# Performance work log

Measured on AMD Instinct MI355X. Metric: run time of the kernel, lower is better.

The kernel has to match this reference:

```python
"""One inference step (1 trunk layer) of a hybrid causal decoder with parallel head groups.

Layer (sandwich RMSNorm + adaLN conditioning on every sub-layer):
  mod = silu(c) @ w_ada + b_ada -> (shift1, scale1, gate1, shift2, scale2, gate2)
  h   = RMSNorm_pre_mix(x) * (1 + scale1) + shift1
  [v_pool | x_conv | B | C] = h @ w_in                         (single combined input projection)
  mixer A (multi-scale pooling, 4 channel groups, trailing windows 2/4/8/16):
      y_A = pool_scale * groupwise_linear(mean_window(v_pool) - v_pool)
  mixer B (short gated conv, 8 heads x 64 channels): y_B = B * dwconv3_causal(C * x_conv)
  x   = x + gate1 * RMSNorm_post_mix([y_A | y_B] @ w_out)     (single output projection)
  h2  = RMSNorm_pre_ffn(x) * (1 + scale2) + shift2
  u   = dwconv3_causal(h2 @ ffn_w_up);  [a | b] = u
  x   = x + gate2 * RMSNorm_post_ffn((silu(a) * b) @ ffn_w_down)

Inputs:
  x_prompt (BATCH, SEQ, D_MODEL), x_sample (DEC_BATCH, DEC_SEQ, D_MODEL)
  state_pool (DEPTH, DEC_BATCH, POOL_BUF, D_POOL)   last 15 pooling-mixer input rows
  state_conv (DEPTH, DEC_BATCH, CONV_W-1, D_CONV)   last 2 rows of C*x_conv
  state_ffn  (DEPTH, DEC_BATCH, CONV_W-1, 2*D_FF)   last 2 up-projected FFN rows
  c_prompt (BATCH, D_MODEL), c_sample (DEC_BATCH, D_MODEL), then per-layer weights (leading DEPTH axis).
Outputs (tuple):
  y_prompt (BATCH, SEQ, D_MODEL), y_sample (DEC_BATCH, DEC_SEQ, D_MODEL),
  new_pool_prompt (DEPTH, BATCH, POOL_BUF, D_POOL), new_conv_prompt (DEPTH, BATCH, CONV_W-1, D_CONV),
  new_ffn_prompt (DEPTH, BATCH, CONV_W-1, 2*D_FF),
  new_pool_sample (DEPTH, DEC_BATCH, POOL_BUF, D_POOL), new_conv_sample (DEPTH, DEC_BATCH, CONV_W-1, D_CONV),
  new_ffn_sample (DEPTH, DEC_BATCH, CONV_W-1, 2*D_FF)
"""
import jax, jax.numpy as jnp
from jax import lax

D_MODEL = 1024
BATCH = 8
SEQ = 2048
DEPTH = 1
DEC_BATCH = 128
DEC_SEQ = 4
PAST_LEN = 16384

D_MIX = D_MODEL
D_POOL = D_MIX // 2
D_CONV = D_MIX - D_POOL
POOL_WINDOWS = (2, 4, 8, 16)
N_POOL_GROUPS = len(POOL_WINDOWS)
POOL_GC = D_POOL // N_POOL_GROUPS
POOL_BUF = max(POOL_WINDOWS) - 1
CONV_W = 3
D_FF = 2816
D_IN_PROJ = D_POOL + 3 * D_CONV
RMS_EPS = 1e-6


def rmsnorm(x, g):
    xf = x.astype(jnp.float32)
    r = xf * lax.rsqrt(jnp.mean(xf * xf, axis=-1, keepdims=True) + RMS_EPS)
    return (r * g.astype(jnp.float32)).astype(x.dtype)


def causal_dwconv(p, w):
    T = p.shape[1] - (CONV_W - 1)
    out = p[:, 0:T] * w[0]
    for k in range(1, CONV_W):
        out = out + p[:, k:k + T] * w[k]
    return out


def pool_mixer(p, pos0, pool_w, pool_scale):
    T = p.shape[1] - POOL_BUF
    pf = p.astype(jnp.float32)
    cs = jnp.concatenate([jnp.zeros_like(pf[:, :1]), jnp.cumsum(pf, axis=1)], axis=1)
    cur = pf[:, POOL_BUF:]
    t = jnp.arange(T, dtype=jnp.int32)
    outs = []
    for g, w in enumerate(POOL_WINDOWS):
        sl = slice(g * POOL_GC, (g + 1) * POOL_GC)
        s = cs[:, POOL_BUF + 1:POOL_BUF + 1 + T, sl] - cs[:, POOL_BUF + 1 - w:POOL_BUF + 1 - w + T, sl]
        cnt = jnp.minimum(w, pos0 + t + 1).astype(jnp.float32)[None, :, None]
        outs.append(s / cnt - cur[..., sl])
    d = jnp.stack(outs, axis=2).astype(p.dtype)
    y = jnp.einsum('btgc,gcd->btgd', d, pool_w)
    return y.reshape(y.shape[0], T, D_POOL) * pool_scale


def trunk_layer(x, c, pool_buf, conv_buf, ffn_buf, pos0, w_ada, b_ada, g_pre_mix, g_post_mix,
                g_pre_ffn, g_post_ffn, w_in, pool_w, pool_scale, conv_w, w_out,
                ffn_w_up, ffn_conv_w, ffn_w_down):
    mod = (jax.nn.silu(c) @ w_ada + b_ada)[:, None, :]
    sh1, sc1, gt1, sh2, sc2, gt2 = jnp.split(mod, 6, axis=-1)
    h = rmsnorm(x, g_pre_mix) * (1 + sc1) + sh1
    proj = h @ w_in
    v_pool, x_conv, gate_b, gate_c = jnp.split(
        proj, [D_POOL, D_POOL + D_CONV, D_POOL + 2 * D_CONV], axis=-1)
    pool_in = jnp.concatenate([pool_buf, v_pool], axis=1)
    y_pool = pool_mixer(pool_in, pos0, pool_w, pool_scale)
    conv_in = jnp.concatenate([conv_buf, gate_c * x_conv], axis=1)
    y_conv = gate_b * causal_dwconv(conv_in, conv_w)
    mix = jnp.concatenate([y_pool, y_conv], axis=-1) @ w_out
    x = x + gt1 * rmsnorm(mix, g_post_mix)
    h2 = rmsnorm(x, g_pre_ffn) * (1 + sc2) + sh2
    up = h2 @ ffn_w_up
    ffn_in = jnp.concatenate([ffn_buf, up], axis=1)
    a, b = jnp.split(causal_dwconv(ffn_in, ffn_conv_w), 2, axis=-1)
    f = (jax.nn.silu(a) * b) @ ffn_w_down
    x = x + gt2 * rmsnorm(f, g_post_ffn)
    return x, pool_in[:, -POOL_BUF:], conv_in[:, -(CONV_W - 1):], ffn_in[:, -(CONV_W - 1):]


def setup_inputs(seed: int = 0) -> dict:
    key = jax.random.key(seed)
    ks = jax.random.split(key, 24)
    f32 = jnp.float32
    nrm = lambda k, s, sc: jax.random.normal(k, s, f32) * sc
    return {
        'x_prompt': nrm(ks[0], (BATCH, SEQ, D_MODEL), 1.0),
        'x_sample': nrm(ks[1], (DEC_BATCH, DEC_SEQ, D_MODEL), 1.0),
        'state_pool': nrm(ks[2], (DEPTH, DEC_BATCH, POOL_BUF, D_POOL), 1.0),
        'state_conv': nrm(ks[3], (DEPTH, DEC_BATCH, CONV_W - 1, D_CONV), 1.0),
        'state_ffn': nrm(ks[4], (DEPTH, DEC_BATCH, CONV_W - 1, 2 * D_FF), 1.0),
        'c_prompt': nrm(ks[5], (BATCH, D_MODEL), 1.0),
        'c_sample': nrm(ks[6], (DEC_BATCH, D_MODEL), 1.0),
        'w_ada': nrm(ks[7], (DEPTH, D_MODEL, 6 * D_MODEL), 0.02),
        'b_ada': nrm(ks[8], (DEPTH, 6 * D_MODEL), 0.02),
        'g_pre_mix': 1.0 + nrm(ks[9], (DEPTH, D_MODEL), 0.05),
        'g_post_mix': 1.0 + nrm(ks[10], (DEPTH, D_MODEL), 0.05),
        'g_pre_ffn': 1.0 + nrm(ks[11], (DEPTH, D_MODEL), 0.05),
        'g_post_ffn': 1.0 + nrm(ks[12], (DEPTH, D_MODEL), 0.05),
        'w_in': nrm(ks[13], (DEPTH, D_MODEL, D_IN_PROJ), D_MODEL ** -0.5),
        'pool_w': nrm(ks[14], (DEPTH, N_POOL_GROUPS, POOL_GC, POOL_GC), POOL_GC ** -0.5),
        'pool_scale': 1.0 + nrm(ks[15], (DEPTH, D_POOL), 0.1),
        'conv_w': nrm(ks[16], (DEPTH, CONV_W, D_CONV), CONV_W ** -0.5),
        'w_out': nrm(ks[17], (DEPTH, D_MIX, D_MODEL), D_MIX ** -0.5),
        'ffn_w_up': nrm(ks[18], (DEPTH, D_MODEL, 2 * D_FF), D_MODEL ** -0.5),
        'ffn_conv_w': nrm(ks[19], (DEPTH, CONV_W, 2 * D_FF), CONV_W ** -0.5),
        'ffn_w_down': nrm(ks[20], (DEPTH, D_FF, D_MODEL), D_FF ** -0.5),
    }


def reference(x_prompt, x_sample, state_pool, state_conv, state_ffn, c_prompt, c_sample,
              w_ada, b_ada, g_pre_mix, g_post_mix, g_pre_ffn, g_post_ffn, w_in, pool_w,
              pool_scale, conv_w, w_out, ffn_w_up, ffn_conv_w, ffn_w_down):
    xp, xs = x_prompt, x_sample
    npp, ncp, nfp, nps, ncs, nfs = [], [], [], [], [], []
    for l in range(DEPTH):
        wl = (w_ada[l], b_ada[l], g_pre_mix[l], g_post_mix[l], g_pre_ffn[l], g_post_ffn[l],
              w_in[l], pool_w[l], pool_scale[l], conv_w[l], w_out[l],
              ffn_w_up[l], ffn_conv_w[l], ffn_w_down[l])
        zp = jnp.zeros((xp.shape[0], POOL_BUF, D_POOL), xp.dtype)
        zc = jnp.zeros((xp.shape[0], CONV_W - 1, D_CONV), xp.dtype)
        zf = jnp.zeros((xp.shape[0], CONV_W - 1, 2 * D_FF), xp.dtype)
        xp, sp, sc, sf = trunk_layer(xp, c_prompt, zp, zc, zf, 0, *wl)
        npp.append(sp); ncp.append(sc); nfp.append(sf)
        xs, sp2, sc2, sf2 = trunk_layer(xs, c_sample, state_pool[l], state_conv[l], state_ffn[l],
                                        PAST_LEN, *wl)
        nps.append(sp2); ncs.append(sc2); nfs.append(sf2)
    return (xp, xs, jnp.stack(npp), jnp.stack(ncp), jnp.stack(nfp),
            jnp.stack(nps), jnp.stack(ncs), jnp.stack(nfs))
```

## Files before the change

kernel.hip:

```cpp
#include <hip/hip_runtime.h>
#include <hip/hip_cooperative_groups.h>
#include <cstdio>
#include <cstdint>
namespace cg = cooperative_groups;
namespace pg8 {
#define PG8_LAS __attribute__((address_space(3)))
typedef unsigned short bf16_t;
typedef short bf16x8 __attribute__((ext_vector_type(8)));
typedef float f32x4 __attribute__((ext_vector_type(4)));
typedef unsigned u32x4 __attribute__((ext_vector_type(4)));
constexpr int BM = 256, BK = 64, HALF = 128, HTB = HALF * BK * 2  , STAGE_BYTES = 8 * HTB, NXCD = 8, WGM = 8;

__host__ __device__ __forceinline__ int lds_byte(int r, int c) { const int st = (r >> 4) * 2 + (c >> 5), rr = r & 15, cc = c & 31, ob = rr * 64 + cc * 2; return st * 1024 + (ob ^ (((ob >> 9) & 1) << 5)); }
__host__ __device__ __forceinline__ void stage_rc(int b, int& R, int& C) { const int st = b / 1024, sb = b % 1024, swz = sb ^ (((sb >> 9) & 1) << 5); R = (st >> 1) * 16 + swz / 64; C = (st & 1) * 32 + (swz % 64) / 2; }
__host__ __device__ __forceinline__ int perm32(int rho) { const int n = rho >> 4, i = rho & 15; return 8 * (i >> 2) + 4 * n + (i & 3); }

struct Unit { int pm, pn, ks; };
struct Gemm { const bf16_t* A; const bf16_t* Bt; int M, N, K; int P = 0; };

struct StaticOrder {
    int nM, nN, nwg, G, c;
    __host__ __device__ void init(int M, int N, int G_, int c_) { nM = M / BM; nN = N / BM; nwg = nM * nN; G = G_; c = c_; }
    __host__ __device__ bool next(int i, Unit& u) const {
        const long L = (long)i * G + c; if (L >= nwg) return false;
// ... 390 lines not shown
        const char* nA = has_next ? (const char*)g.A + (size_t)nxt.pm * tstep + nxt.ks * sstep : cA; const char* nB = has_next ? (const char*)g.Bt + (size_t)nxt.pn * tstep + nxt.ks * sstep : cB;
        for (int t = 0; t < nt; t += 2) {
            const bool last = (t == nt - 2);
            const char* a1 = cA + (size_t)(t + 1) * kstep;
            const char* a2 = last ? nA : cA + (size_t)(t + 2) * kstep; const char* b2 = last ? nB : cB + (size_t)(t + 2) * kstep;
            const char* a3 = a2 + kstep; const char* b3 = b2 + kstep;
            if (last && has_next) S.a_ready(nxt);
            if constexpr (SP2) {
            PG8_LDB(B0, 0, 0); PG8_LDB(B1, 0, 1); PG8_SCHED; PG8_LDA(At, 0, 0); PG8_STAGE(PG8_SA(1, 1), a1 + hstep, voffA);
            PG8_WAIT_V(8); PG8_WAIT_L(0); PG8_BAR; PG8_MMA(0, 0, At, B0); PG8_MMA(0, 1, At, B1); PG8_BAR; PG8_SCHED;
            PG8_LDA(At, 0, 1); PG8_STAGE(PG8_SB(0, 0), b2, voffB); PG8_STAGE(PG8_SB(0, 1), b2 + hstep, voffB); PG8_STAGE(PG8_SA(0, 0), a2, voffA);
            PG8_WAIT_V(8); PG8_WAIT_L(0); PG8_BAR; PG8_MMA(1, 0, At, B0); PG8_MMA(1, 1, At, B1); PG8_BAR; PG8_SCHED;
            PG8_LDB(B0, 1, 0); PG8_LDB(B1, 1, 1); PG8_SCHED; PG8_LDA(At, 1, 0); PG8_STAGE(PG8_SA(0, 1), a2 + hstep, voffA);
            PG8_WAIT_V(8); PG8_WAIT_L(0); PG8_BAR; PG8_MMA(0, 0, At, B0); PG8_MMA(0, 1, At, B1); PG8_BAR; PG8_SCHED;
            PG8_LDA(At, 1, 1); PG8_STAGE(PG8_SB(1, 0), b3, voffB); PG8_STAGE(PG8_SB(1, 1), b3 + hstep, voffB); PG8_STAGE(PG8_SA(1, 0), a3, voffA);
            PG8_WAIT_V(8); PG8_WAIT_L(0); PG8_BAR; PG8_MMA(1, 0, At, B0); PG8_MMA(1, 1, At, B1); PG8_BAR; PG8_SCHED;
            } else {
            PG8_LDB(B0, 0, 0); PG8_SCHED; PG8_LDA(At, 0, 0); PG8_STAGE(PG8_SA(1, 1), a1 + hstep, voffA);
            PG8_WAIT_L(8); PG8_BAR; PG8_WAIT_L(0); PG8_MMA(0, 0, At, B0); PG8_BAR; PG8_SCHED;
            PG8_LDB(B1, 0, 1); PG8_STAGE(PG8_SB(0, 0), b2, voffB);
            PG8_BAR; PG8_WAIT_L(0); PG8_MMA(0, 1, At, B1); PG8_BAR;
            PG8_LDA(At, 0, 1); PG8_STAGE(PG8_SA(0, 0), a2, voffA);
            PG8_BAR; PG8_WAIT_L(0); PG8_MMA(1, 0, At, B0); PG8_BAR; PG8_SCHED;
            PG8_STAGE(PG8_SB(0, 1), b2 + hstep, voffB);
            PG8_WAIT_V(6); PG8_BAR; PG8_MMA(1, 1, At, B1); PG8_BAR;
            PG8_LDB(B0, 1, 0); PG8_SCHED; PG8_LDA(At, 1, 0); PG8_STAGE(PG8_SA(0, 1), a2 + hstep, voffA);
            PG8_WAIT_L(8); PG8_BAR; PG8_WAIT_L(0); PG8_MMA(0, 0, At, B0); PG8_BAR; PG8_SCHED;
            PG8_LDB(B1, 1, 1); PG8_STAGE(PG8_SB(1, 0), b3, voffB);
            PG8_BAR; PG8_WAIT_L(0); PG8_MMA(0, 1, At, B1); PG8_BAR;
            PG8_LDA(At, 1, 1); PG8_STAGE(PG8_SA(1, 0), a3, voffA);
            PG8_BAR; PG8_WAIT_L(0); PG8_MMA(1, 0, At, B0); PG8_BAR; PG8_SCHED;
            PG8_STAGE(PG8_SB(1, 1), b3 + hstep, voffB);
            PG8_WAIT_V(6); PG8_BAR; PG8_MMA(1, 1, At, B1); PG8_BAR;
            }
        }
        if constexpr (ALIGN_EPI) { if (wr == 0) PG8_BAR; }
        if constexpr (!Epi::AFTER_DRAIN) { E(acc, cur, wr, wc, fr, fq); S.done(cur); }
        if (!has_next) break;
#pragma unroll
        for (int a = 0; a < 2; ++a)
#pragma unroll
            for (int b = 0; b < 2; ++b)
#pragma unroll
                for (int m = 0; m < 4; ++m)
#pragma unroll
                    for (int n = 0; n < 2; ++n) acc[a][b][m][n] = (f32x4){0.f, 0.f, 0.f, 0.f};
        cur = nxt; cA = nA; cB = nB; ++ui;
        if constexpr (ALIGN_EPI) { if (wr == 1) PG8_BAR; }
    }
    PG8_WAIT_V(0);
    if constexpr (!ALIGN_EPI) { if (wr == 0) PG8_BAR; }
    PG8_BAR;
    if constexpr (Epi::AFTER_DRAIN) { E.fused(acc, cur, wr, wc, fr, fq, lds, wid, lane); S.done(cur); }
#undef PG8_SA
#undef PG8_SB
#undef PG8_STAGE
#undef PG8_LDA
#undef PG8_LDB
#undef PG8_MMA
#undef PG8_WAIT_V
#undef PG8_WAIT_L
#undef PG8_BAR
#undef PG8_SCHED
}
}
#define LAS __attribute__((address_space(3)))
typedef unsigned short bf16;
typedef unsigned v4u __attribute__((ext_vector_type(4)));
typedef unsigned v2u __attribute__((ext_vector_type(2)));
typedef float f32x4 __attribute__((ext_vector_type(4)));
typedef float f32x2v __attribute__((ext_vector_type(2)));
typedef short bf16x8 __attribute__((ext_vector_type(8)));
#ifndef REPMASK
#define REPMASK 0
#endif
#ifndef MK_COOP
#define MK_COOP 1
#endif
constexpr int NWAVES = 8, NPHASE = 10;
constexpr int PP = 1536;
constexpr int MP = 16384, MS = 512, M = MP + MS, D = 1024, DIN = 2048, DFF = 2816, DUP = 5632, NBATCH = 136, NMOD = 6144;
constexpr float EPS = 1e-6f;
constexpr size_t MiB = 1u << 20;
constexpr size_t WS_CTL = 0, CTL_ZERO_BYTES = 1 * MiB, WS_MOD = 1 * MiB, WS_WIN = 5 * MiB, WS_WOUT = 9 * MiB, WS_WUP = 11 * MiB, WS_WDN = 22 * MiB, WS_EDGE = 28 * MiB,
                 WS_H = 34 * MiB, WS_DY = 67 * MiB, WS_PROJ = 100 * MiB, WS_MIX = 100 * MiB, WS_G = 67 * MiB, WS_F = 160 * MiB, WS_XB = 228 * MiB, WS_PART = 200 * MiB  , WS_X1 = 168 * MiB  , WS_END = 256 * MiB;
constexpr int CNT_BANK_WORDS = 64 * 64;
constexpr size_t O_Y = 0, O_NPP = 17301504, O_NCP = 17362944, O_NFP = 17371136, O_NPS = 17461248, O_NCS = 18444288, O_NFS = 18575360, O_END = 20017152;
constexpr int RING_BYTES = 131072, EB_OFF = 131072, LDS_BYTES = 147456;
#define LDS_WAIT() asm volatile("s_waitcnt lgkmcnt(0)" ::: "memory")

__device__ __forceinline__ unsigned f2bf(float f) { unsigned u = __builtin_bit_cast(unsigned, f); return (u + 0x7fffu + ((u >> 16) & 1u)) >> 16; }
__device__ __forceinline__ unsigned pk2(float lo, float hi) { unsigned r; asm("v_cvt_pk_bf16_f32 %0, %1, %2" : "=v"(r) : "v"(lo), "v"(hi)); return r; }
__device__ __forceinline__ void unpack8(v4u v, float (&f)[8]) {
    f[0] = __builtin_bit_cast(float, v.x << 16); f[1] = __builtin_bit_cast(float, v.x & 0xffff0000u);
    f[2] = __builtin_bit_cast(float, v.y << 16); f[3] = __builtin_bit_cast(float, v.y & 0xffff0000u);
    f[4] = __builtin_bit_cast(float, v.z << 16); f[5] = __builtin_bit_cast(float, v.z & 0xffff0000u);
    f[6] = __builtin_bit_cast(float, v.w << 16); f[7] = __builtin_bit_cast(float, v.w & 0xffff0000u);
}
__device__ __forceinline__ v4u pack8(const float (&f)[8]) { v4u o; o.x = pk2(f[0], f[1]); o.y = pk2(f[2], f[3]); o.z = pk2(f[4], f[5]); o.w = pk2(f[6], f[7]); return o; }
__device__ __forceinline__ float wave_sum(float v) {
#pragma unroll
    for (int o = 1; o < 64; o <<= 1) v += __shfl_xor(v, o);
    return v;
}
__device__ __forceinline__ float silu_f(float a) { return a * __builtin_amdgcn_rcpf(1.0f + __expf(-a)); }

struct Args { const float* in[21]; float* out; unsigned char* ws; int ph_lo, ph_hi; };
enum { I_XP = 0, I_XS, I_SPOOL, I_SCONV, I_SFFN, I_CP, I_CS, I_WADA, I_BADA, I_GPREMIX, I_GPOSTMIX, I_GPREFFN, I_GPOSTFFN, I_WIN, I_POOLW, I_POOLS, I_CONVW, I_WOUT, I_WUP, I_FCONVW, I_WDN };

__device__ __forceinline__ const float* xrow(const Args& a, int m) { return m < MP ? a.in[I_XP] + (size_t)m * D : a.in[I_XS] + (size_t)(m - MP) * D; }
__device__ __forceinline__ int batch_of(int m) { return m < MP ? (m >> 11) : 8 + ((m - MP) >> 2); }

__device__ __forceinline__ void tr_item(const float* W, int ldw, int k0, int n0, bf16* WT, int ldt, int drow0, int dk0, LAS float* scr, int lane) {
    float tv[64];
#pragma unroll
    for (int i = 0; i < 64; ++i) tv[i] = W[(size_t)(k0 + i) * ldw + n0 + lane];
    __builtin_amdgcn_sched_barrier(0);
#pragma unroll
    for (int i = 0; i < 64; ++i) scr[i * 65 + lane] = tv[i];
    LDS_WAIT(); asm volatile("" ::: "memory");
    const int c = lane & 7;
#pragma unroll
    for (int j = 0; j < 8; ++j) { const int n = (lane >> 3) + 8 * j; const LAS float* sp = scr + (8 * c) * 65 + n;
        v4u o; o.x = pk2(sp[0 * 65], sp[1 * 65]); o.y = pk2(sp[2 * 65], sp[3 * 65]); o.z = pk2(sp[4 * 65], sp[5 * 65]); o.w = pk2(sp[6 * 65], sp[7 * 65]);
        *(v4u*)(WT + (size_t)(drow0 + n) * ldt + dk0 + 8 * c) = o; }
    LDS_WAIT(); asm volatile("" ::: "memory");
}

__device__ __forceinline__ void weight_items(const Args& a, LAS unsigned char* lds, int lane, int wave, int it0, int step, int cnt, int lim);
__device__ __forceinline__ void p0_prologue(const Args& a, LAS unsigned char* lds, int tid, int lane, int wave) {
    unsigned char* ws = a.ws;
    bf16* Win_t = (bf16*)(ws + WS_WIN); bf16* Wout_t = (bf16*)(ws + WS_WOUT); bf16* Wup_t = (bf16*)(ws + WS_WUP); bf16* Wdn_t = (bf16*)(ws + WS_WDN);
    float* mod = (float*)(ws + WS_MOD);
    const int G = gridDim.x, gw = blockIdx.x * NWAVES + wave, NGW = G * NWAVES;
    for (int i = blockIdx.x * 512 + tid; i < 16384; i += G * 512) ((unsigned*)(ws + WS_CTL))[i] = 0u;
    {
        LAS float* red = (LAS float*)lds;
        const int fr = lane & 15, fq = lane >> 4;
        for (int wi = blockIdx.x; wi < NMOD / 32; wi += G) {
            const int n0 = wi * 32, kb = wave * 128 + fq * 8;
            f32x4 acc[9][2];
#pragma unroll
            for (int rb = 0; rb < 9; ++rb) { acc[rb][0] = (f32x4){0.f, 0.f, 0.f, 0.f}; acc[rb][1] = acc[rb][0]; }
            LAS unsigned char* sa = lds + 32768 + wave * 12288;
            const int arow = lane >> 3, akk = (lane & 7) * 4;
            f32x2v wn[8];
#pragma unroll
            for (int i = 0; i < 8; ++i) wn[i] = *(const f32x2v*)(a.in[I_WADA] + (size_t)(kb + i) * NMOD + n0 + 2 * fr);
#pragma unroll 1
            for (int ks = 0; ks < 4; ++ks) {
                float wv[2][8];
#pragma unroll
                for (int i = 0; i < 8; ++i) { wv[0][i] = wn[i].x; wv[1][i] = wn[i].y; }
                { const int k1 = kb + (ks < 3 ? ks + 1 : 3) * 32;
#pragma unroll
                  for (int i = 0; i < 8; ++i) wn[i] = *(const f32x2v*)(a.in[I_WADA] + (size_t)(k1 + i) * NMOD + n0 + 2 * fr); }
                f32x4 cl[18];
#pragma unroll
                for (int j = 0; j < 18; ++j) { int row = 8 * j + arow; row = row < NBATCH ? row : NBATCH - 1;
                    cl[j] = *(const f32x4*)((row < 8 ? a.in[I_CP] + (size_t)row * D : a.in[I_CS] + (size_t)(row - 8) * D) + wave * 128 + ks * 32 + akk); }
                __builtin_amdgcn_sched_barrier(0);
#pragma unroll
                for (int j = 0; j < 18; ++j) { v2u w; w.x = pk2(silu_f(cl[j].x), silu_f(cl[j].y)); w.y = pk2(silu_f(cl[j].z), silu_f(cl[j].w));
                    *(LAS v2u*)(sa + (8 * j + arow) * 80 + akk * 2) = w; }
                const bf16x8 b0 = __builtin_bit_cast(bf16x8, pack8(wv[0])), b1 = __builtin_bit_cast(bf16x8, pack8(wv[1]));
                LDS_WAIT(); asm volatile("" ::: "memory");
#pragma unroll
                for (int rb = 0; rb < 9; ++rb) {
                    const bf16x8 af = *(const LAS bf16x8*)(sa + (rb * 16 + fr) * 80 + fq * 16);
                    acc[rb][0] = __builtin_amdgcn_mfma_f32_16x16x32_bf16(b0, af, acc[rb][0], 0, 0, 0);
                    acc[rb][1] = __builtin_amdgcn_mfma_f32_16x16x32_bf16(b1, af, acc[rb][1], 0, 0, 0);
                }
                LDS_WAIT(); asm volatile("" ::: "memory");
            }
            __syncthreads();
#pragma unroll
            for (int st = 4; st >= 1; st >>= 1) {
                LAS float* slot = (LAS float*)(lds + 32768) + (wave & (st - 1)) * (18 * 256);
                if (wave >= st && wave < 2 * st) {
#pragma unroll
                    for (int rb = 0; rb < 9; ++rb)
#pragma unroll
                        for (int cb = 0; cb < 2; ++cb)
#pragma unroll
                            for (int e = 0; e < 4; ++e) slot[((rb * 2 + cb) * 4 + e) * 64 + lane] = acc[rb][cb][e];
                }
                __syncthreads();
                if (wave < st) {
#pragma unroll
                    for (int rb = 0; rb < 9; ++rb)
#pragma unroll
                        for (int cb = 0; cb < 2; ++cb)
#pragma unroll
                            for (int e = 0; e < 4; ++e) acc[rb][cb][e] += slot[((rb * 2 + cb) * 4 + e) * 64 + lane];
                }
                __syncthreads();
            }
            if (wave == 0) {
#pragma unroll
                for (int rb = 0; rb < 9; ++rb) { const int row = rb * 16 + fr, col = n0 + 8 * fq;
                    const f32x4 lo = (f32x4){acc[rb][0][0], acc[rb][1][0], acc[rb][0][1], acc[rb][1][1]} + *(const f32x4*)(a.in[I_BADA] + col);
                    const f32x4 hi = (f32x4){acc[rb][0][2], acc[rb][1][2], acc[rb][0][3], acc[rb][1][3]} + *(const f32x4*)(a.in[I_BADA] + col + 4);
                    if (row < NBATCH) { *(f32x4*)(mod + (size_t)row * NMOD + col) = lo; *(f32x4*)(mod + (size_t)row * NMOD + col + 4) = hi; } }
            }
            __syncthreads();
        }
    }
    if (G == 256) { if (blockIdx.x >= 192) weight_items(a, lds, lane, wave, ((int)blockIdx.x - 192) * 8 + wave, 512, 6, 2688); }
    else weight_items(a, lds, lane, wave, gw, NGW, (4800 + NGW - 1) / NGW, 4800);
}

__device__ __forceinline__ void weight_items(const Args& a, LAS unsigned char* lds, int lane, int wave, int it0, int step, int cnt, int lim) {
    unsigned char* ws = a.ws;
    bf16* Win_t = (bf16*)(ws + WS_WIN); bf16* Wout_t = (bf16*)(ws + WS_WOUT); bf16* Wup_t = (bf16*)(ws + WS_WUP); bf16* Wdn_t = (bf16*)(ws + WS_WDN);
    LAS float* scr = (LAS float*)(lds + wave * 17408);
    constexpr int I_FOLD = 2048, I_IN = 16 * 32, I_OUT = 8 * 16, I_UP = 16 * 88;
        for (int ii = 0; ii < cnt; ++ii) {
            int r = it0 + ii * step; if (r >= lim) break;
            if (r < I_FOLD) {
                const int k0 = (r >> 6) * 16, n0 = (r & 63) * 16, gb = (k0 >> 7) * 128, rr = lane & 15, q = lane >> 4;
                f32x4 pw[8], ps[8]; float wo[32];
                const f32x4* pwp = (const f32x4*)(a.in[I_POOLW] + (size_t)(k0 + rr) * 128 + q * 32); const f32x4* psp = (const f32x4*)(a.in[I_POOLS] + gb + q * 32);
#pragma unroll
                for (int i = 0; i < 8; ++i) { pw[i] = pwp[i]; ps[i] = psp[i]; }
#pragma unroll
                for (int sidx = 0; sidx < 32; ++sidx) wo[sidx] = a.in[I_WOUT][(size_t)(gb + q * 32 + sidx) * D + n0 + rr];
                __builtin_amdgcn_sched_barrier(0);
                f32x4 acc = (f32x4){0.f, 0.f, 0.f, 0.f};
#pragma unroll
                for (int sidx = 0; sidx < 32; ++sidx) acc = __builtin_amdgcn_mfma_f32_16x16x4f32(pw[sidx >> 2][sidx & 3], ps[sidx >> 2][sidx & 3] * wo[sidx], acc, 0, 0, 0);
                v2u o; o.x = pk2(acc[0], acc[1]); o.y = pk2(acc[2], acc[3]);
                *(v2u*)(Wout_t + (size_t)(n0 + rr) * D + k0 + 4 * q) = o;
                continue;
            } r -= I_FOLD;
            if (r < I_IN) { const int kb = r / 32, nb = r % 32, n0 = 64 * nb;
                const int jx = (n0 - 512) & 511, drow0 = n0 < 512 ? n0 : (n0 < 1024 ? 1024 + (jx >> 7) * 256 + (jx & 127) : (n0 < 1536 ? n0 - 512 : 1024 + (((n0 - 1536) >> 7) * 256) + 128 + ((n0 - 1536) & 127)));
                tr_item(a.in[I_WIN], DIN, 64 * kb, n0, Win_t, D, drow0, 64 * kb, scr, lane); continue; } r -= I_IN;
            if (r < I_OUT) { const int kb = r / 16, nb = r % 16; tr_item(a.in[I_WOUT] + (size_t)512 * D, D, 64 * kb, 64 * nb, Wout_t, D, 64 * nb, 512 + 64 * kb, scr, lane); continue; } r -= I_OUT;
            if (r < I_UP) { const int kb = r / 88, nb = r % 88, n0 = 64 * nb;
                const int drow0 = n0 < DFF ? (n0 / 128) * 256 + (n0 % 128) : ((n0 - DFF) / 128) * 256 + 128 + ((n0 - DFF) % 128);
                tr_item(a.in[I_WUP], DUP, 64 * kb, n0, Wup_t, D, drow0, 64 * kb, scr, lane); continue; } r -= I_UP;
            { const int kb = r / 16, nb = r % 16; tr_item(a.in[I_WDN], D, 64 * kb, 64 * nb, Wdn_t, DFF, 64 * nb, 64 * kb, scr, lane); }
        }
}

__device__ __forceinline__ void p1_norm(const Args& a, int lane, int wave) {
    bf16* H = (bf16*)(a.ws + WS_H); const float* mod = (const float*)(a.ws + WS_MOD);
    const int gw = blockIdx.x * NWAVES + wave, NGW = gridDim.x * NWAVES;
    for (int mb = gw; mb < M; mb += 4 * NGW) {
        f32x4 v[4][4];
#pragma unroll
        for (int r = 0; r < 4; ++r) { const int m = mb + r * NGW; const float* xr = xrow(a, m < M ? m : mb);
#pragma unroll
            for (int j = 0; j < 4; ++j) v[r][j] = *(const f32x4*)(xr + 4 * lane + 256 * j); }
        __builtin_amdgcn_sched_barrier(0);
#pragma unroll
        for (int r = 0; r < 4; ++r) {
            const int m = mb + r * NGW; if (m >= M) break;
            const float* md = mod + (size_t)batch_of(m) * NMOD;
            float ss = 0.f;
#pragma unroll
            for (int j = 0; j < 4; ++j) ss += (v[r][j].x * v[r][j].x + v[r][j].y * v[r][j].y) + (v[r][j].z * v[r][j].z + v[r][j].w * v[r][j].w);
            const float rstd = 1.0f / sqrtf(wave_sum(ss) * (1.0f / D) + EPS);
#pragma unroll
            for (int j = 0; j < 4; ++j) { const int col = 4 * lane + 256 * j;
                const f32x4 g = *(const f32x4*)(a.in[I_GPREMIX] + col), sc = *(const f32x4*)(md + 1024 + col), sh = *(const f32x4*)(md + col);
                const f32x4 o = v[r][j] * rstd * g * (1.0f + sc) + sh;
                v2u w; w.x = pk2(o.x, o.y); w.y = pk2(o.z, o.w); *(v2u*)(H + (size_t)m * D + col) = w; }
        }
    }
}

__device__ __forceinline__ void ldpart8(const float* part, size_t sstride, int nsl, size_t off, float (&v)[8]) {
    f32x4 a = (f32x4){0.f, 0.f, 0.f, 0.f}, b = a;
    for (int sl = 0; sl < nsl; ++sl) { a += *(const f32x4*)(part + sl * sstride + off); b += *(const f32x4*)(part + sl * sstride + off + 4); }
    v[0] = a.x; v[1] = a.y; v[2] = a.z; v[3] = a.w; v[4] = b.x; v[5] = b.y; v[6] = b.z; v[7] = b.w;
}
__device__ __forceinline__ void st8(float* o, const float (&v)[8]) { *(f32x4*)o = (f32x4){v[0], v[1], v[2], v[3]}; *(f32x4*)(o + 4) = (f32x4){v[4], v[5], v[6], v[7]}; }
__device__ __forceinline__ void ld8(const float* p, float (&v)[8]) { const f32x4 a = *(const f32x4*)p, b = *(const f32x4*)(p + 4); v[0] = a.x; v[1] = a.y; v[2] = a.z; v[3] = a.w; v[4] = b.x; v[5] = b.y; v[6] = b.z; v[7] = b.w; }
template <int W>
__device__ __forceinline__ void pool_pair(const bf16* PROJ, bf16* DY, float* npp, const int (&rows)[2], int j0, bool hasB) {
    v4u cv[2], hv[2][W - 1];
#pragma unroll
    for (int r = 0; r < 2; ++r) { const int t = rows[r] & 2047; const bf16* pr = PROJ + (size_t)rows[r] * PP + j0; cv[r] = *(const v4u*)pr;
#pragma unroll
        for (int i = 1; i < W; ++i) hv[r][i - 1] = *(const v4u*)(pr - (size_t)(i <= t ? i : 0) * PP); }
    __builtin_amdgcn_sched_barrier(0);
#pragma unroll
    for (int r = 0; r < 2; ++r) { if (r == 1 && !hasB) break;
        const int m = rows[r], b = m >> 11, t = m & 2047; float cur[8], s[8];
        unpack8(cv[r], cur);
#pragma unroll
        for (int e = 0; e < 8; ++e) s[e] = cur[e];
#pragma unroll
        for (int i = 1; i < W; ++i) { float tmp[8]; unpack8(hv[r][i - 1], tmp);
#pragma unroll
            for (int e = 0; e < 8; ++e) s[e] += (i <= t) ? tmp[e] : 0.f; }
        const float inv = 1.0f / (float)((t + 1) < W ? (t + 1) : W); float d[8];
        if (t >= 2033) st8(npp + (size_t)(b * 15 + (t - 2033)) * 512 + j0, cur);
#pragma unroll
        for (int e = 0; e < 8; ++e) d[e] = s[e] * inv - cur[e];
        *(v4u*)(DY + (size_t)m * D + j0) = pack8(d); }
}
__device__ __forceinline__ void p3_mixer(const Args& a, int tid) {
    const bf16* PROJ = (const bf16*)(a.ws + WS_PROJ); bf16* DY = (bf16*)(a.ws + WS_DY);
    const float* PART = (const float*)(a.ws + WS_PART); constexpr size_t PS = (size_t)MS * DIN;
    float* npp = a.out + O_NPP; float* ncp = a.out + O_NCP; float* nps = a.out + O_NPS; float* ncs = a.out + O_NCS;
    const long NT = (long)gridDim.x * 512;
    for (long it = (long)blockIdx.x * 512 + tid; it < (long)MP * 128; it += 2 * NT) {
        const int q = (int)(it & 127), mA = (int)(it >> 7); const bool hasB = (it + NT) < (long)MP * 128; const int mB = hasB ? (int)((it + NT) >> 7) : mA;
        const int mm[2] = {mA, mB};
        if (q < 64) {
            const int g = mA & 3, j0 = g * 128 + (q & 15) * 8;
            const int rows[2] = {(mA & ~3) + (q >> 4), (mB & ~3) + (q >> 4)};
            if (g == 0) pool_pair<2>(PROJ, DY, npp, rows, j0, hasB);
            else if (g == 1) pool_pair<4>(PROJ, DY, npp, rows, j0, hasB);
            else if (g == 2) pool_pair<8>(PROJ, DY, npp, rows, j0, hasB);
            else pool_pair<16>(PROJ, DY, npp, rows, j0, hasB);
        } else {
            const int j0 = 8 * (q - 64);
            v4u rcx[2][3], rb[2];
#pragma unroll
            for (int r = 0; r < 2; ++r) { const int t = mm[r] & 2047; const bf16* pr = PROJ + (size_t)mm[r] * PP + j0; rb[r] = *(const v4u*)(pr + 512);
#pragma unroll
                for (int k = 0; k < 3; ++k) { const int kk = t >= k ? k : 0; rcx[r][k] = *(const v4u*)(pr - (size_t)kk * PP + 1024); } }
            const float* cwp = a.in[I_CONVW] + j0; float w0[8], w1[8], w2[8];
            ld8(cwp, w0); ld8(cwp + 512, w1); ld8(cwp + 1024, w2);
            __builtin_amdgcn_sched_barrier(0);
#pragma unroll
            for (int r = 0; r < 2; ++r) { if (r == 1 && !hasB) break;
                const int m = mm[r], b = m >> 11, t = m & 2047; float bv[8], cx[3][8], y[8];
                unpack8(rb[r], bv);
#pragma unroll
                for (int k = 0; k < 3; ++k) { float c2[8]; unpack8(rcx[r][k], c2);
#pragma unroll
                    for (int e = 0; e < 8; ++e) cx[k][e] = t >= k ? c2[e] : 0.f; }
#pragma unroll
                for (int e = 0; e < 8; ++e) y[e] = bv[e] * (w0[e] * cx[2][e] + w1[e] * cx[1][e] + w2[e] * cx[0][e]);
                *(v4u*)(DY + (size_t)m * D + 512 + j0) = pack8(y);
                if (t >= 2046) st8(ncp + (size_t)(b * 2 + t - 2046) * 512 + j0, cx[0]); }
        }
    }
    for (long it = (long)MP * 128 + (long)blockIdx.x * 512 + tid; it < (long)M * 128; it += NT) {
        const int m = (int)(it >> 7), q = (int)(it & 127);
        {
            const int sr = m - MP, b = sr >> 2, t = sr & 3;
            if (q < 64) {
                const int j0 = 8 * q, w = 2 << (j0 >> 7);
                float cur[8], s[8];
                ldpart8(PART, PS, 4, (size_t)sr * DIN + j0, cur);
#pragma unroll
                for (int e = 0; e < 8; ++e) s[e] = cur[e];
                for (int i = 1; i < w; ++i) { float tmp[8];
                    if (t - i >= 0) ldpart8(PART, PS, 4, (size_t)(sr - i) * DIN + j0, tmp); else ld8(a.in[I_SPOOL] + (size_t)(b * 15 + 15 + t - i) * 512 + j0, tmp);
#pragma unroll
                    for (int e = 0; e < 8; ++e) s[e] += tmp[e]; }
                st8(nps + (size_t)(b * 15 + 11 + t) * 512 + j0, cur);
                for (int i = t; i < 11; i += 4) { float tmp[8]; ld8(a.in[I_SPOOL] + (size_t)(b * 15 + i + 4) * 512 + j0, tmp); st8(nps + (size_t)(b * 15 + i) * 512 + j0, tmp); }
                const float inv = 1.0f / (float)w; float d[8];
#pragma unroll
                for (int e = 0; e < 8; ++e) d[e] = s[e] * inv - cur[e];
                *(v4u*)(DY + (size_t)m * D + j0) = pack8(d);
            } else {
                const int j0 = 8 * (q - 64);
                float xv[8], bv[8], cv[8], cx[3][8];
                const int xcol = 1024 + (j0 >> 7) * 256 + (j0 & 127);
                ldpart8(PART, PS, 4, (size_t)sr * DIN + 512 + j0, bv);
#pragma unroll
                for (int k = 0; k < 3; ++k) {
                    if (t - k >= 0) { ldpart8(PART, PS, 4, (size_t)(sr - k) * DIN + xcol, xv); ldpart8(PART, PS, 4, (size_t)(sr - k) * DIN + xcol + 128, cv);
#pragma unroll
                        for (int e = 0; e < 8; ++e) cx[k][e] = cv[e] * xv[e]; }
                    else ld8(a.in[I_SCONV] + (size_t)(b * 2 + 2 + t - k) * 512 + j0, cx[k]);
                }
                const float* cwp = a.in[I_CONVW] + j0; float w0[8], w1[8], w2[8], y[8];
                ld8(cwp, w0); ld8(cwp + 512, w1); ld8(cwp + 1024, w2);
#pragma unroll
                for (int e = 0; e < 8; ++e) y[e] = bv[e] * (w0[e] * cx[2][e] + w1[e] * cx[1][e] + w2[e] * cx[0][e]);
                *(v4u*)(DY + (size_t)m * D + 512 + j0) = pack8(y);
                if (t >= 2) st8(ncs + (size_t)(b * 2 + t - 2) * 512 + j0, cx[0]);
            }
        }
    }
}

__device__ __forceinline__ void p5_rowwise1(const Args& a, int lane, int wave, unsigned* done_cnt) {
    const float* MIX = (const float*)(a.ws + WS_MIX); bf16* H = (bf16*)(a.ws + WS_H); const float* mod = (const float*)(a.ws + WS_MOD); float* Y = a.out + O_Y;
    const int gw = blockIdx.x * NWAVES + wave, NGW = gridDim.x * NWAVES;
    int m0 = MP + gw, mstep = NGW;
    if (gridDim.x == 256) { m0 = blockIdx.x >= 192 ? MP + ((int)blockIdx.x - 192) * NWAVES + wave : M; mstep = M; }
    for (int m = m0; m < M; m += mstep) {
        const float* xr = xrow(a, m); const float* md = mod + (size_t)batch_of(m) * NMOD; const float* mr = (const float*)(a.ws + WS_PART) + (size_t)(m - MP) * D;
        f32x4 v[4]; float ss = 0.f;
#pragma unroll
        for (int j = 0; j < 4; ++j) { v[j] = (*(const f32x4*)(mr + 4 * lane + 256 * j) + *(const f32x4*)(mr + (size_t)MS * D + 4 * lane + 256 * j)) + (*(const f32x4*)(mr + 2 * (size_t)MS * D + 4 * lane + 256 * j) + *(const f32x4*)(mr + 3 * (size_t)MS * D + 4 * lane + 256 * j)); ss += (v[j].x * v[j].x + v[j].y * v[j].y) + (v[j].z * v[j].z + v[j].w * v[j].w); }
        const float r1 = 1.0f / sqrtf(wave_sum(ss) * (1.0f / D) + EPS);
        float s2 = 0.f;
#pragma unroll
        for (int j = 0; j < 4; ++j) { const int col = 4 * lane + 256 * j;
            const f32x4 x = *(const f32x4*)(xr + col), g = *(const f32x4*)(a.in[I_GPOSTMIX] + col), gt = *(const f32x4*)(md + 2048 + col);
            v[j] = x + gt * (v[j] * r1 * g);
            *(f32x4*)(Y + (size_t)m * D + col) = v[j];
            s2 += (v[j].x * v[j].x + v[j].y * v[j].y) + (v[j].z * v[j].z + v[j].w * v[j].w); }
        const float r2 = 1.0f / sqrtf(wave_sum(s2) * (1.0f / D) + EPS);
#pragma unroll
        for (int j = 0; j < 4; ++j) { const int col = 4 * lane + 256 * j;
            const f32x4 g = *(const f32x4*)(a.in[I_GPREFFN] + col), sc = *(const f32x4*)(md + 4096 + col), sh = *(const f32x4*)(md + 3072 + col);
            const f32x4 o = v[j] * r2 * g * (1.0f + sc) + sh;
            v2u w; w.x = pk2(o.x, o.y); w.y = pk2(o.z, o.w); *(v2u*)(H + (size_t)m * D + col) = w; }
        __threadfence();
        if (lane == 0) __hip_atomic_fetch_add(done_cnt, 1u, __ATOMIC_RELAXED, __HIP_MEMORY_SCOPE_AGENT);
    }
}

__device__ __forceinline__ void fixup_tile(const Args& a, int pm, int tid) {
    if ((pm & 7) == 0 || pm >= 64) return;
    const float* edge = (const float*)(a.ws + WS_EDGE); bf16* Gb = (bf16*)(a.ws + WS_G); const float* cw = a.in[I_FCONVW];
    for (int idx = tid; idx < DFF; idx += 512) {
        const int pn = idx >> 7, rho = idx & 127;
        const float* et = edge + (size_t)(pm * 22 + pn) * 1024; const float* eb = edge + (size_t)((pm - 1) * 22 + pn) * 1024 + 512;
        float u0[2], u1[2];
#pragma unroll
        for (int h = 0; h < 2; ++h) { const int tc = rho + 128 * h, c = h * DFF + idx;
            const float pb0 = eb[tc], pb1 = eb[256 + tc], t0 = et[tc], t1 = et[256 + tc];
            const float w0 = cw[c], w1 = cw[DUP + c], w2 = cw[2 * DUP + c];
            u0[h] = w0 * pb0 + w1 * pb1 + w2 * t0; u1[h] = w0 * pb1 + w1 * t0 + w2 * t1; }
        Gb[(size_t)(pm * 256) * DFF + idx] = (bf16)f2bf(silu_f(u0[0]) * u0[1]);
        Gb[(size_t)(pm * 256 + 1) * DFF + idx] = (bf16)f2bf(silu_f(u1[0]) * u1[1]);
    }
}

__device__ __forceinline__ void p9_rows(const Args& a, int lane, int m0, int m1, int mstep) {
    const float* Fb = (const float*)(a.ws + WS_F); const float* mod = (const float*)(a.ws + WS_MOD); float* Y = a.out + O_Y;
    for (int m = m0; m < m1; m += mstep) {
        const float* md = mod + (size_t)batch_of(m) * NMOD; const float* fr = (const float*)(a.ws + WS_PART) + (size_t)(m - MP) * D;
        f32x4 v[4]; float ss = 0.f;
#pragma unroll
        for (int j = 0; j < 4; ++j) { v[j] = *(const f32x4*)(fr + 4 * lane + 256 * j);
#pragma unroll
            for (int sl = 1; sl < 11; ++sl) v[j] += *(const f32x4*)(fr + sl * (size_t)MS * D + 4 * lane + 256 * j); ss += (v[j].x * v[j].x + v[j].y * v[j].y) + (v[j].z * v[j].z + v[j].w * v[j].w); }
        const float r1 = 1.0f / sqrtf(wave_sum(ss) * (1.0f / D) + EPS);
#pragma unroll
        for (int j = 0; j < 4; ++j) { const int col = 4 * lane + 256 * j;
            const f32x4 x = *(const f32x4*)(Y + (size_t)m * D + col), g = *(const f32x4*)(a.in[I_GPOSTFFN] + col), gt = *(const f32x4*)(md + 5120 + col);
            *(f32x4*)(Y + (size_t)m * D + col) = x + gt * (v[j] * r1 * g); }
    }
}

template <int NI, int NJ, int U>
__device__ __forceinline__ void sgemm_block(f32x4 (&acc)[NI][NJ], const bf16* ap, const bf16* bp, int K) {
    bf16x8 af[U][NI], bfr[U][NJ];
#pragma unroll
    for (int u = 0; u < U; ++u) {
#pragma unroll
        for (int i = 0; i < NI; ++i) af[u][i] = *(const bf16x8*)(ap + (size_t)i * 16 * K + u * 32);
#pragma unroll
        for (int j = 0; j < NJ; ++j) bfr[u][j] = *(const bf16x8*)(bp + (size_t)j * 16 * K + u * 32);
    }
    __builtin_amdgcn_sched_barrier(0);
#pragma unroll
    for (int u = 0; u < U; ++u)
#pragma unroll
        for (int i = 0; i < NI; ++i)
#pragma unroll
            for (int j = 0; j < NJ; ++j) acc[i][j] = __builtin_amdgcn_mfma_f32_16x16x32_bf16(bfr[u][j], af[u][i], acc[i][j], 0, 0, 0);
    __builtin_amdgcn_sched_barrier(0);
}
template <int NI, int NJ, int U, int NKS, class Epi>
__device__ __forceinline__ void sgemm_tile(const bf16* A, const bf16* Bt, int K, LAS unsigned char* lds, int tid, int lane, int wave, const Epi& epi) {
    LAS float* red = (LAS float*)lds;
    for (int i = tid; i < NI * NJ * 256; i += 512) red[i] = 0.f;
    __syncthreads();
    const int fr = lane & 15, fq = lane >> 4, kw = K / 8;
    const bf16* ap = A + (size_t)fr * K + wave * kw + fq * 8; const bf16* bp = Bt + (size_t)fr * K + wave * kw + fq * 8;
    f32x4 acc[NI][NJ];
#pragma unroll
    for (int i = 0; i < NI; ++i)
#pragma unroll
        for (int j = 0; j < NJ; ++j) acc[i][j] = (f32x4){0.f, 0.f, 0.f, 0.f};
#pragma unroll 1
    for (int ks = 0; ks + U <= NKS; ks += U) sgemm_block<NI, NJ, U>(acc, ap + ks * 32, bp + ks * 32, K);
    if constexpr (NKS % U != 0) sgemm_block<NI, NJ, NKS % U>(acc, ap + (NKS - NKS % U) * 32, bp + (NKS - NKS % U) * 32, K);
#pragma unroll
    for (int i = 0; i < NI; ++i)
#pragma unroll
        for (int j = 0; j < NJ; ++j)
#pragma unroll
            for (int e = 0; e < 4; ++e) __hip_atomic_fetch_add(red + ((i * NJ + j) * 4 + e) * 64 + lane, acc[i][j][e], __ATOMIC_RELAXED, __HIP_MEMORY_SCOPE_WORKGROUP);
    __syncthreads();
    for (int blk = wave; blk < NI * NJ; blk += 8) { const int i = blk / NJ, j = blk % NJ; const LAS float* rp = red + blk * 256 + lane; epi(i * 16 + fr, j * 16 + 4 * fq, (f32x4){rp[0], rp[64], rp[128], rp[192]}); }
    __syncthreads();
}

#define XB_TMO      128
#define XB_XCNT(j)  (256  + 64 * (j))
#define XB_XSUB(j)  (1280 + 64 * (j))
#define XB_XGEN(j)  (2304 + 64 * (j))
#define XB_TOP      3328
#define XB_TOPGEN   3392
#define XCD_BAR_WORDS 3456
#define XB_SPIN_CAP (1u << 18)

__device__ __forceinline__ unsigned xb_ld(unsigned* p)              { return __hip_atomic_load(p, __ATOMIC_RELAXED, __HIP_MEMORY_SCOPE_AGENT); }
__device__ __forceinline__ unsigned xb_add(unsigned* p, unsigned v) { return __hip_atomic_fetch_add(p, v, __ATOMIC_RELAXED, __HIP_MEMORY_SCOPE_AGENT); }
__device__ __forceinline__ unsigned xb_xcc_id() { return (unsigned)__builtin_amdgcn_s_getreg((3 << 11) | 20) & 0xFu; }
#define XB_SPIN(cond, bar) do { unsigned _sp = 0; while (cond) { __builtin_amdgcn_s_sleep(1); \
    if ((++_sp & 255u) == 0u) { if (xb_ld(&(bar)[XB_TMO])) break; if (_sp > XB_SPIN_CAP) { atomicAdd(&(bar)[XB_TMO], 1u); break; } } } } while (0)

struct XcdBarrier {
    unsigned* bar; unsigned x;
    volatile LAS unsigned* st;
};

__device__ __forceinline__ XcdBarrier xcd_barrier_post(unsigned* bar, volatile LAS unsigned* st) {
    XcdBarrier b; b.bar = bar; b.x = xb_xcc_id(); b.st = st;
    if (threadIdx.x == 0) (void)xb_add(&bar[XB_XCNT(b.x)], 1u);
    return b;
}
__device__ __forceinline__ void xcd_barrier_complete(unsigned* bar, unsigned x, unsigned& nloc, unsigned& nx) {
    const unsigned G = gridDim.x * gridDim.y * gridDim.z;
    unsigned sum, cnt, mine, sp = 0u;
    for (;;) {
        sum = 0u; cnt = 0u; mine = 0u;
#pragma unroll
        for (unsigned j = 0; j < 16; ++j) { const unsigned c = xb_ld(&bar[XB_XCNT(j)]); sum += c; cnt += (c > 0u) ? 1u : 0u; mine = (j == x) ? c : mine; }
        if (sum == G) break;
        __builtin_amdgcn_s_sleep(1);
        if ((++sp & 255u) == 0u) { if (xb_ld(&bar[XB_TMO])) break; if (sp > XB_SPIN_CAP) { atomicAdd(&bar[XB_TMO], 1u); break; } }
    }
    nloc = mine > 0u ? mine : 1u; nx = cnt > 0u ? cnt : 1u;
}

__device__ __forceinline__ void xcd_barrier(const XcdBarrier& b) {
    asm volatile("s_waitcnt vmcnt(0)" ::: "memory");
    __syncthreads();
    if (threadIdx.x == 0) {
        unsigned* bar = b.bar;
        __builtin_amdgcn_s_waitcnt(0);
        unsigned nloc = b.st[0], nx = b.st[1];
        if (nloc == 0u) { xcd_barrier_complete(bar, b.x, nloc, nx); b.st[0] = nloc; b.st[1] = nx; }
        const unsigned old = xb_add(&bar[XB_XSUB(b.x)], 1u);
        const unsigned gen = old / nloc;
        if (old + 1u == (gen + 1u) * nloc) {
            __builtin_amdgcn_fence(__ATOMIC_RELEASE, "agent");
            asm volatile("s_waitcnt vmcnt(0)" ::: "memory");
            const unsigned og = xb_add(&bar[XB_TOP], 1u);
            const unsigned tg = og / nx;
            if (og + 1u == (tg + 1u) * nx) xb_add(&bar[XB_TOPGEN], 1u);
            else XB_SPIN(xb_ld(&bar[XB_TOPGEN]) == tg, bar);
            __builtin_amdgcn_fence(__ATOMIC_ACQUIRE, "agent");
            xb_add(&bar[XB_XGEN(b.x)], 1u);
            asm volatile("s_waitcnt vmcnt(0)" ::: "memory");
        } else {
            XB_SPIN(xb_ld(&bar[XB_XGEN(b.x)]) == gen, bar);
            __builtin_amdgcn_fence(__ATOMIC_ACQUIRE, "agent");
            asm volatile("s_waitcnt vmcnt(0)" ::: "memory");
        }
    }
    __syncthreads();
}

__global__ void __launch_bounds__(NWAVES * 64, 2) fwd_mk(Args args) {
    extern __shared__ __attribute__((aligned(16))) unsigned char lds_raw[];
    LAS unsigned char* lds = (LAS unsigned char*)lds_raw;
    const int tid = threadIdx.x, lane = tid & 63, wave = __builtin_amdgcn_readfirstlane(tid >> 6);
    const int lo = args.ph_lo, hi = args.ph_hi, G = gridDim.x;
    unsigned char* ws = args.ws;
#define IN(k) (lo <= (k) && (k) < hi)
#define REP(k) for (int rep_ = 0; rep_ <= ((REPMASK >> (k)) & 1); ++rep_)
#define SEAM(k) do { if (IN(k) && IN((k) + 1)) xcd_barrier(bar); } while (0)
    volatile LAS unsigned* MISC = (volatile LAS unsigned*)(lds + EB_OFF + 12288);
    if (tid < 2) MISC[tid] = 0u;
    __syncthreads();
    XcdBarrier bar; bar.bar = (unsigned*)(ws + WS_CTL) + 16384; bar.x = 0; bar.st = MISC;
    if (hi - lo > 1) bar = xcd_barrier_post((unsigned*)(ws + WS_CTL) + 16384, MISC);
    if (lo < -1) cg::this_grid().sync();
    if (IN(0)) { p0_prologue(args, lds, tid, lane, wave); } SEAM(0);
    if (IN(1)) { p1_norm(args, lane, wave); } SEAM(1);
    if (IN(2)) {
        pg8::Gemm g{(const bf16*)(ws + WS_H), (const bf16*)(ws + WS_WIN), MP, DIN, D}; pg8::StaticOrder S; S.init(MP, DIN, G, (int)blockIdx.x);
        pg8::EpiProj E{(bf16*)(ws + WS_PROJ)};
        pg8::gemm_phase<pg8::EpiProj, pg8::StaticOrder, true, true>(lds, g, S, E);
        { pg8::Gemm gs{(const bf16*)(ws + WS_H), (const bf16*)(ws + WS_WIN), M, DIN, 256, D}; pg8::SliceOrder Ss{DIN / 256, 4, (int)blockIdx.x};
          pg8::EpiF32Part Es{(float*)(ws + WS_PART), DIN, (size_t)MS * DIN};
          pg8::gemm_phase<pg8::EpiF32Part, pg8::SliceOrder, true, true>(lds, gs, Ss, Es); }
        if (G == 256 && blockIdx.x >= 64) weight_items(args, lds, lane, wave, 2688 + ((int)blockIdx.x - 64) * 8 + wave, 1536, 1, 4096);
    } SEAM(2);
    if (IN(3)) { p3_mixer(args, tid); } SEAM(3);
    if (IN(4)) {
        { pg8::Gemm g{(const bf16*)(ws + WS_DY), (const bf16*)(ws + WS_WOUT), MP, D, D}; pg8::StaticOrder S; S.init(MP, D, G, (int)blockIdx.x);
          unsigned* ctl = (unsigned*)(ws + WS_CTL); unsigned* xb = (unsigned*)(ws + WS_XB);
          pg8::PanelRms st1{xb, ctl, EPS}, st2{xb + 65536, ctl + CNT_BANK_WORDS, EPS};
          pg8::EpiMixNorm E{args.in[I_XP], (bf16*)(ws + WS_X1), (bf16*)(ws + WS_H), (const float*)(ws + WS_MOD), args.in[I_GPOSTMIX], args.in[I_GPREFFN], st1, st2};
          if (G == 256) pg8::gemm_phase<pg8::EpiMixNorm, pg8::StaticOrder, false, true>(lds, g, S, E); }
        __syncthreads();
        { pg8::Gemm gs{(const bf16*)(ws + WS_DY), (const bf16*)(ws + WS_WOUT), M, D, 256, D}; pg8::SliceOrder Ss{D / 256, 4, (int)blockIdx.x};
          pg8::EpiF32Part Es{(float*)(ws + WS_PART), D, (size_t)MS * D};
          pg8::gemm_phase<pg8::EpiF32Part, pg8::SliceOrder, true, true>(lds, gs, Ss, Es); }
        if (G == 256 && blockIdx.x >= 32) weight_items(args, lds, lane, wave, 4096 + ((int)blockIdx.x - 32) * 8 + wave, 1792, 1, 4800);
    } SEAM(4);
    if (IN(6)) {
        unsigned* cnt5 = (unsigned*)(ws + WS_CTL) + 3 * CNT_BANK_WORDS + 64;
        p5_rowwise1(args, lane, wave, cnt5);
        pg8::Gemm g{(const bf16*)(ws + WS_H), (const bf16*)(ws + WS_WUP), M, DUP, D}; pg8::UpOrder S; S.init(M, DUP, G, (int)blockIdx.x); S.ready = cnt5; S.need = MS;
        pg8::EpiUpGate E{(bf16*)(ws + WS_G), args.in[I_FCONVW], args.in[I_SFFN], args.out + O_NFP, args.out + O_NFS, (float*)(ws + WS_EDGE), (LAS float*)(lds + EB_OFF)};
        pg8::gemm_phase<pg8::EpiUpGate, pg8::UpOrder, true, true>(lds, g, S, E);
    } SEAM(6);
    if (IN(8)) {
        { pg8::Gemm g{(const bf16*)(ws + WS_G), (const bf16*)(ws + WS_WDN), MP, D, DFF}; pg8::StaticOrder S; S.init(MP, D, G, (int)blockIdx.x);
          { pg8::Unit u; for (int i = 0; S.next(i, u); ++i) fixup_tile(args, u.pm, tid); asm volatile("s_waitcnt vmcnt(0)" ::: "memory"); __syncthreads(); }
          pg8::PanelRms st{(unsigned*)(ws + WS_XB) + 131072, (unsigned*)(ws + WS_CTL) + 2 * CNT_BANK_WORDS, EPS};
          pg8::EpiFfnNorm E{(const bf16*)(ws + WS_X1), args.out + O_Y, (const float*)(ws + WS_MOD), args.in[I_GPOSTFFN], st};
          if (G == 256) pg8::gemm_phase<pg8::EpiFfnNorm, pg8::StaticOrder, false, true>(lds, g, S, E); }
        __syncthreads();
        { pg8::Gemm gs{(const bf16*)(ws + WS_G), (const bf16*)(ws + WS_WDN), M, D, 256, DFF}; pg8::SliceOrder Ss{D / 256, 11, (int)blockIdx.x};
          pg8::EpiF32Part Es{(float*)(ws + WS_PART), D, (size_t)MS * D};
          pg8::gemm_phase<pg8::EpiF32Part, pg8::SliceOrder, true, true>(lds, gs, Ss, Es); }
    } SEAM(8);
    if (IN(9)) { const int gw = blockIdx.x * NWAVES + wave; p9_rows(args, lane, MP + gw, M, G * NWAVES); }
#undef IN
#undef SEAM
}
// ... 27 lines not shown
```

Baseline: 647.9 us.

## Restructure pooling mixer to process adjacent rows per lane with shared window loads

The pooling part of the mixer phase now gives each lane two adjacent rows. One set of W+1 loads is reused to form both rows' window sums, and the second sum is derived by a sliding update. Work is split wave-uniformly: one loop handles pooling groups per wave, a separate loop handles the gated-conv channels for row pairs. This removes redundant window reloads and intra-wave branch divergence between the pool and conv paths. It assumes MP is even and that the row-pair mapping covers every row exactly once.

```diff
diff --git a/kernel.hip b/kernel.hip
--- a/kernel.hip
+++ b/kernel.hip
@@ -716,22 +716,49 @@
         for (int e = 0; e < 8; ++e) d[e] = s[e] * inv - cur[e];
         *(v4u*)(DY + (size_t)m * D + j0) = pack8(d); }
 }
+template <int W>
+__device__ __forceinline__ void pool_adj(const bf16* PROJ, bf16* DY, float* npp, int r0, int j0) {
+    const int r1 = r0 + 1, t1 = r1 & 2047, b = r1 >> 11;
+    const bf16* p1 = PROJ + (size_t)r1 * PP + j0;
+    v4u hv[W + 1];
+#pragma unroll
+    for (int k = 0; k <= W; ++k) hv[k] = *(const v4u*)(p1 - (size_t)(k <= t1 ? k : 0) * PP);
+    __builtin_amdgcn_sched_barrier(0);
+    float c1[8], c0[8], s0[8], vw[8];
+    unpack8(hv[0], c1); unpack8(hv[1], c0);
+#pragma unroll
+    for (int e = 0; e < 8; ++e) s0[e] = c0[e];
+#pragma unroll
+    for (int k = 2; k <= W; ++k) { float tmp[8]; unpack8(hv[k], tmp);
+#pragma unroll
+        for (int e = 0; e < 8; ++e) { const float v = (k <= t1) ? tmp[e] : 0.f; s0[e] += v; if (k == W) vw[e] = v; } }
+    const int t0 = t1 - 1;
+    const float i0 = 1.0f / (float)((t0 + 1) < W ? (t0 + 1) : W), i1 = 1.0f / (float)((t1 + 1) < W ? (t1 + 1) : W);
+    float d0[8], d1[8];
+#pragma unroll
+    for (int e = 0; e < 8; ++e) { d0[e] = s0[e] * i0 - c0[e]; d1[e] = (s0[e] + c1[e] - vw[e]) * i1 - c1[e]; }
+    if (t0 >= 2033) st8(npp + (size_t)(b * 15 + (t0 - 2033)) * 512 + j0, c0);
+    if (t1 >= 2033) st8(npp + (size_t)(b * 15 + (t1 - 2033)) * 512 + j0, c1);
+    *(v4u*)(DY + (size_t)r0 * D + j0) = pack8(d0);
+    *(v4u*)(DY + (size_t)r1 * D + j0) = pack8(d1);
+}
 __device__ __forceinline__ void p3_mixer(const Args& a, int tid) {
     const bf16* PROJ = (const bf16*)(a.ws + WS_PROJ); bf16* DY = (bf16*)(a.ws + WS_DY);
     const float* PART = (const float*)(a.ws + WS_PART); constexpr size_t PS = (size_t)MS * DIN;
     float* npp = a.out + O_NPP; float* ncp = a.out + O_NCP; float* nps = a.out + O_NPS; float* ncs = a.out + O_NCS;
     const long NT = (long)gridDim.x * 512;
-    for (long it = (long)blockIdx.x * 512 + tid; it < (long)MP * 128; it += 2 * NT) {
-        const int q = (int)(it & 127), mA = (int)(it >> 7); const bool hasB = (it + NT) < (long)MP * 128; const int mB = hasB ? (int)((it + NT) >> 7) : mA;
+    const int lane_ = tid & 63, gwv = blockIdx.x * NWAVES + (tid >> 6), NGWV = gridDim.x * NWAVES;
+    for (int pw = gwv; pw < MP / 2; pw += NGWV) {
+        const int g = pw & 3, r0 = (pw >> 2) * 8 + 2 * (lane_ >> 4), j0 = g * 128 + (lane_ & 15) * 8;
+        if (g == 0) pool_adj<2>(PROJ, DY, npp, r0, j0);
+        else if (g == 1) pool_adj<4>(PROJ, DY, npp, r0, j0);
+        else if (g == 2) pool_adj<8>(PROJ, DY, npp, r0, j0);
+        else pool_adj<16>(PROJ, DY, npp, r0, j0);
+    }
+    for (int cwi = gwv; cwi < MP / 2; cwi += NGWV) {
+        const int q = 64 + lane_, mA = cwi, mB = cwi + MP / 2; const bool hasB = true;
         const int mm[2] = {mA, mB};
-        if (q < 64) {
-            const int g = mA & 3, j0 = g * 128 + (q & 15) * 8;
-            const int rows[2] = {(mA & ~3) + (q >> 4), (mB & ~3) + (q >> 4)};
-            if (g == 0) pool_pair<2>(PROJ, DY, npp, rows, j0, hasB);
-            else if (g == 1) pool_pair<4>(PROJ, DY, npp, rows, j0, hasB);
-            else if (g == 2) pool_pair<8>(PROJ, DY, npp, rows, j0, hasB);
-            else pool_pair<16>(PROJ, DY, npp, rows, j0, hasB);
-        } else {
+        {
             const int j0 = 8 * (q - 64);
             v4u rcx[2][3], rb[2];
 #pragma unroll
```

Result: no change. 642.6 us (-0.8%).
